# Kernel optimization log

Hardware: AMD Instinct MI355X
Metric: run time of the kernel (lower is better)

The kernel has to match this reference:

```python
import math
import jax, jax.numpy as jnp
from jax import lax
import numpy as np

D_MODEL = 1024
BATCH = 8
SEQ = 2048
DEPTH = 2

GRID_W = 64
CTX_LEN = 256
QBLOCK = 128
ROPE_BASE = 10000.0
EPS = 1e-6
RNN_WIDTH = D_MODEL
RNN_BLOCKS = 8
RNN_BLOCK_W = RNN_WIDTH // RNN_BLOCKS
CONV_W = 4
LRU_C = 8.0
MLA_HEADS = 16
MLA_Q_RANK = 3 * D_MODEL // 8
MLA_KV_RANK = D_MODEL // 4
MLA_NOPE = 64
MLA_ROPE = 32
MLA_V = 64
MLA_SCALE = (MLA_NOPE + MLA_ROPE) ** -0.5
DIFF_HEADS = 8
DIFF_HD = 64
DIFF_V = 2 * DIFF_HD
DIFF_SCALE = DIFF_HD ** -0.5
FFN_HIDDEN = -(-8 * D_MODEL // (3 * 256)) * 256
N_BRANCH = 3
IN_SPLITS = (RNN_WIDTH, RNN_WIDTH, MLA_Q_RANK, MLA_KV_RANK, MLA_ROPE,
             DIFF_HEADS * 2 * DIFF_HD, DIFF_HEADS * 2 * DIFF_HD, DIFF_HEADS * DIFF_V,
             N_BRANCH * D_MODEL)
IN_COLS = sum(IN_SPLITS)


def _rmsnorm(x, g):
    xf = x.astype(jnp.float32)
    y = xf * lax.rsqrt(jnp.mean(xf * xf, axis=-1, keepdims=True) + EPS)
    return (y * g.astype(jnp.float32)).astype(x.dtype)


def _split_cols(p, sizes):
    idx = np.cumsum(sizes)[:-1].tolist()
    return jnp.split(p, idx, axis=-1)


def _axial_rope_tables(T, rot_dim):
    rows = T // GRID_W
    row_ids = jnp.repeat(jnp.arange(rows, dtype=jnp.float32), GRID_W)
    col_ids = jnp.tile(jnp.arange(GRID_W, dtype=jnp.float32), rows)
    n = rot_dim // 4
    freqs = ROPE_BASE ** (-jnp.arange(n, dtype=jnp.float32) / n)
    ang = jnp.concatenate([row_ids[:, None] * freqs, col_ids[:, None] * freqs], axis=-1)
    return jnp.cos(ang), jnp.sin(ang)


def _apply_rope(x, cos, sin):
    shp = x.shape
    xf = x.astype(jnp.float32).reshape(shp[:-1] + (shp[-1] // 2, 2))
    bshape = (1, cos.shape[0]) + (1,) * (x.ndim - 3) + (cos.shape[1],)
    c = cos.reshape(bshape)
    s = sin.reshape(bshape)
    x1, x2 = xf[..., 0], xf[..., 1]
    out = jnp.stack([x1 * c - x2 * s, x1 * s + x2 * c], axis=-1)
    return out.reshape(shp).astype(x.dtype)


def _attention(q, k, v, mix_w, scale):
    B, Tq, M, H, dk = q.shape
    nb = Tq // QBLOCK
    qb = jnp.moveaxis(q.reshape(B, nb, QBLOCK, M, H, dk), 1, 0)
    w = mix_w.astype(jnp.float32)

    def block(qi):
        s = jnp.einsum('bqmhd,bkmhd->bmhqk', qi, k).astype(jnp.float32) * scale
        p = jnp.einsum('m,bmhqk->bhqk', w, jax.nn.softmax(s, axis=-1))
        return jnp.einsum('bhqk,bkhd->bqhd', p.astype(v.dtype), v)

    o = lax.map(block, qb)
    return jnp.moveaxis(o, 0, 1).reshape(B, Tq, H, v.shape[-1])


def _centred_dwconv(x, w, b):
    T = x.shape[1]
    left = CONV_W // 2
    xp = jnp.pad(x, ((0, 0), (left, CONV_W - 1 - left), (0, 0)))
    y = b + xp[:, 0:T] * w[0]
    for j in range(1, CONV_W):
        y = y + xp[:, j:j + T] * w[j]
    return y


def _lru_coeffs(x, wa, ba, wi, bi, lam):
    B, T, W = x.shape
    xb = x.reshape(B, T, RNN_BLOCKS, RNN_BLOCK_W)
    gr = jnp.einsum('btnc,rncd->rbtnd', xb, wa).reshape(2, B, T, W) + ba[:, None, None, :]
    gi = jnp.einsum('btnc,rncd->rbtnd', xb, wi).reshape(2, B, T, W) + bi[:, None, None, :]
    r = jax.nn.sigmoid(gr.astype(jnp.float32))
    i = jax.nn.sigmoid(gi.astype(jnp.float32))
    log_a = -LRU_C * r * jax.nn.softplus(-lam.astype(jnp.float32))[:, None, None, :]
    a = jnp.exp(log_a)
    b = jnp.sqrt(-jnp.expm1(2.0 * log_a)) * i * x.astype(jnp.float32)
    return a, b


def _scan_combine(e1, e2):
    a1, b1 = e1
    a2, b2 = e2
    return a1 * a2, a2 * b1 + b2


def _linear_scan(a, b, reverse, h0=None):
    a_cum, h = lax.associative_scan(_scan_combine, (a, b), reverse=reverse, axis=1)
    if h0 is not None:
        h = h + a_cum * h0[:, None, :]
    return h


def _mla_q(cq, lp, rope):
    B, T, _ = cq.shape
    q = (_rmsnorm(cq, lp['mla_qn_g']) @ lp['mla_w_uq']).reshape(B, T, MLA_HEADS, MLA_NOPE + MLA_ROPE)
    q = _rmsnorm(q, lp['mla_q_g'])
    if rope is not None:
        q = jnp.concatenate([q[..., :MLA_NOPE], _apply_rope(q[..., MLA_NOPE:], *rope)], axis=-1)
    return q[:, :, None]


def _mla_kv(ckv, kr, lp, rope):
    B, T, _ = ckv.shape
    kv = (_rmsnorm(ckv, lp['mla_kvn_g']) @ lp['mla_w_ukv']).reshape(B, T, MLA_HEADS, MLA_NOPE + MLA_V)
    k = jnp.concatenate([kv[..., :MLA_NOPE],
                         jnp.broadcast_to(kr[:, :, None, :], (B, T, MLA_HEADS, MLA_ROPE))], axis=-1)
    k = _rmsnorm(k, lp['mla_k_g'])
    if rope is not None:
        k = jnp.concatenate([k[..., :MLA_NOPE], _apply_rope(k[..., MLA_NOPE:], *rope)], axis=-1)
    return k[:, :, None], kv[..., MLA_NOPE:]


def _diff_qk(t, g, rope):
    B, T, _ = t.shape
    u = jnp.moveaxis(t.reshape(B, T, DIFF_HEADS, 2, DIFF_HD), 3, 2)
    u = _rmsnorm(u, g)
    if rope is not None:
        u = _apply_rope(u, *rope)
    return u


def _merge(y_a, rg, o_b, o_c, mg, lp, lam_init):
    B, T, _ = rg.shape
    br_a = (y_a.astype(rg.dtype) * jax.nn.gelu(rg)) @ lp['w_br_a']
    br_b = o_b.reshape(B, T, MLA_HEADS * MLA_V) @ lp['w_br_b']
    oc = _rmsnorm(o_c, lp['diff_subln_g']) * (1.0 - lam_init)
    br_c = oc.reshape(B, T, DIFF_HEADS * DIFF_V) @ lp['w_br_c']
    ga, gb, gc = jnp.split(jax.nn.sigmoid(mg), N_BRANCH, axis=-1)
    return (ga * br_a + gb * br_b + gc * br_c) @ lp['w_out']


def _ffn(h, lp):
    gate, up = jnp.split(h @ lp['w_ffn_in'], 2, axis=-1)
    return (jax.nn.silu(gate) * up) @ lp['w_ffn_out']


def _layer(x, xc, mod, mod_c, lp, rope_mla, rope_diff, lam_init, need_ctx):
    sh1, sc1, g1, sh2, sc2, g2 = jnp.split(mod, 6, axis=-1)
    csh1, csc1, cg1, csh2, csc2, cg2 = jnp.split(mod_c, 6, axis=-1)
    h = _rmsnorm(x, lp['norm1_g']) * (1.0 + sc1) + sh1
    hc = _rmsnorm(xc, lp['norm1_g']) * (1.0 + csc1) + csh1
    rx, rg, cq, ckv, kr, dq, dk, dv, mg = _split_cols(h @ lp['w_in'], IN_SPLITS)
    rxc, rgc, cqc, ckvc, krc, dqc, dkc, dvc, mgc = _split_cols(hc @ lp['w_in'], IN_SPLITS)
    B, T, _ = x.shape
    C = xc.shape[1]

    a, b = _lru_coeffs(_centred_dwconv(rx, lp['conv_w'], lp['conv_b']),
                       lp['lru_wa'], lp['lru_ba'], lp['lru_wi'], lp['lru_bi'], lp['lru_lambda'])
    ac, bc = _lru_coeffs(_centred_dwconv(rxc, lp['conv_w'], lp['conv_b']),
                         lp['lru_wa'], lp['lru_ba'], lp['lru_wi'], lp['lru_bi'], lp['lru_lambda'])
    hcf = _linear_scan(ac[0], bc[0], False)
    hcb = _linear_scan(ac[1], bc[1], True)
    y_a = _linear_scan(a[0], b[0], False, hcf[:, -1]) + _linear_scan(a[1], b[1], True, hcb[:, 0])

    k_l, v_l = _mla_kv(ckv, kr, lp, rope_mla)
    k_c, v_c = _mla_kv(ckvc, krc, lp, None)
    ones1 = jnp.ones((1,), jnp.float32)
    o_b = _attention(_mla_q(cq, lp, rope_mla), jnp.concatenate([k_l, k_c], axis=1),
                     jnp.concatenate([v_l, v_c], axis=1), ones1, MLA_SCALE)

    dl = lp['diff_lambda'].astype(jnp.float32)
    lam = jnp.exp(jnp.sum(dl[0] * dl[1])) - jnp.exp(jnp.sum(dl[2] * dl[3])) + lam_init
    wc = jnp.stack([jnp.ones((), jnp.float32), -lam])
    kd_l = _diff_qk(dk, lp['diff_k_g'], rope_diff)
    kd_c = _diff_qk(dkc, lp['diff_k_g'], None)
    vd_l = dv.reshape(B, T, DIFF_HEADS, DIFF_V)
    vd_c = dvc.reshape(B, C, DIFF_HEADS, DIFF_V)
    o_c = _attention(_diff_qk(dq, lp['diff_q_g'], rope_diff), jnp.concatenate([kd_l, kd_c], axis=1),
                     jnp.concatenate([vd_l, vd_c], axis=1), wc, DIFF_SCALE)

    x = x + g1 * _merge(y_a, rg, o_b, o_c, mg, lp, lam_init)
    x = x + g2 * _ffn(_rmsnorm(x, lp['norm2_g']) * (1.0 + sc2) + sh2, lp)

    if need_ctx:
        o_bc = _attention(_mla_q(cqc, lp, None), k_c, v_c, ones1, MLA_SCALE)
        o_cc = _attention(_diff_qk(dqc, lp['diff_q_g'], None), kd_c, vd_c, wc, DIFF_SCALE)
        xc = xc + cg1 * _merge(hcf + hcb, rgc, o_bc, o_cc, mgc, lp, lam_init)
        xc = xc + cg2 * _ffn(_rmsnorm(xc, lp['norm2_g']) * (1.0 + csc2) + csh2, lp)
    return x, xc


def setup_inputs(seed: int = 0) -> dict:
    key = jax.random.key(seed)
    ks = iter(jax.random.split(key, 40))
    L = DEPTH
    f32 = jnp.float32

    def nrm(shape, fan_in):
        return jax.random.normal(next(ks), shape, f32) * fan_in ** -0.5

    def gain(shape):
        return 1.0 + 0.02 * jax.random.normal(next(ks), shape, f32)

    def small(shape):
        return 0.01 * jax.random.normal(next(ks), shape, f32)

    u = jax.random.uniform(next(ks), (L, 2, RNN_WIDTH), f32, 0.9, 0.999)
    a0 = u ** (1.0 / LRU_C)
    lru_lambda = jnp.log(a0) - jnp.log1p(-a0)
    return {
        'x': jax.random.normal(next(ks), (BATCH, SEQ, D_MODEL), f32),
        'c': jax.random.normal(next(ks), (BATCH, D_MODEL), f32),
        'ctx': jax.random.normal(next(ks), (BATCH, CTX_LEN, D_MODEL), f32),
        'c_ctx': jax.random.normal(next(ks), (D_MODEL,), f32),
        'w_mod': nrm((L, D_MODEL, 6 * D_MODEL), D_MODEL),
        'b_mod': small((L, 6 * D_MODEL)),
        'norm1_g': gain((L, D_MODEL)),
        'norm2_g': gain((L, D_MODEL)),
        'w_in': nrm((L, D_MODEL, IN_COLS), D_MODEL),
        'conv_w': nrm((L, CONV_W, RNN_WIDTH), CONV_W),
        'conv_b': small((L, RNN_WIDTH)),
        'lru_wa': nrm((L, 2, RNN_BLOCKS, RNN_BLOCK_W, RNN_BLOCK_W), RNN_BLOCK_W),
        'lru_ba': small((L, 2, RNN_WIDTH)),
        'lru_wi': nrm((L, 2, RNN_BLOCKS, RNN_BLOCK_W, RNN_BLOCK_W), RNN_BLOCK_W),
        'lru_bi': small((L, 2, RNN_WIDTH)),
        'lru_lambda': lru_lambda,
        'mla_qn_g': gain((L, MLA_Q_RANK)),
        'mla_w_uq': nrm((L, MLA_Q_RANK, MLA_HEADS * (MLA_NOPE + MLA_ROPE)), MLA_Q_RANK),
        'mla_kvn_g': gain((L, MLA_KV_RANK)),
        'mla_w_ukv': nrm((L, MLA_KV_RANK, MLA_HEADS * (MLA_NOPE + MLA_V)), MLA_KV_RANK),
        'mla_q_g': gain((L, MLA_NOPE + MLA_ROPE)),
        'mla_k_g': gain((L, MLA_NOPE + MLA_ROPE)),
        'diff_q_g': gain((L, DIFF_HD)),
        'diff_k_g': gain((L, DIFF_HD)),
        'diff_lambda': 0.1 * jax.random.normal(next(ks), (L, 4, DIFF_HD), f32),
        'diff_subln_g': gain((L, DIFF_V)),
        'w_br_a': nrm((L, RNN_WIDTH, D_MODEL), RNN_WIDTH),
# ... rest of the reference not shown
```

## Files before the change

kernel.hip:

```cpp
#include <hip/hip_runtime.h>
#include <hip/hip_cooperative_groups.h>
#include <cstdio>
#include <cstdint>
namespace cg = cooperative_groups;

#ifndef ONE_LAUNCH
#define ONE_LAUNCH 1
#endif

typedef unsigned short bf16_t;
typedef short bf16x8 __attribute__((ext_vector_type(8)));
typedef float f32x4 __attribute__((ext_vector_type(4)));
typedef float f32x16 __attribute__((ext_vector_type(16)));
#define DI __device__ __forceinline__

constexpr int D = 1024, T = 2048, CT = 256, HB = 4;
constexpr int ML = HB * T;
constexpr int MC = HB * CT;
constexpr int MH = ML + MC;
constexpr int NKEY = T + CT;
constexpr int N1 = 5888;
constexpr int FH = 2816;
constexpr int INC = 8864;
constexpr float EPS = 1e-6f;
// ... 330 lines not shown
    gemm_core<4>(acc, H + (size_t)tm * 128 * 1024, 1024, W + (size_t)tn * 128 * 1024, 1024, 1024, lds);
    const int rowb = tm * 128 + wr * 64 + fr;
    if (tn < 8) {
      bf16_t* O = (bf16_t*)(P.ws + OFF_RX);
#pragma unroll
      for (int mi = 0; mi < 4; ++mi)
#pragma unroll
        for (int ni = 0; ni < 4; ++ni) store4bf(O + (size_t)(rowb + mi * 16) * 1024 + tn * 128 + wc * 64 + ni * 16 + fq * 4, acc[mi][ni]);
    } else if (tn < 16) {
      bf16_t* O = (bf16_t*)(P.ws + OFF_GRG);
#pragma unroll
      for (int mi = 0; mi < 4; ++mi)
#pragma unroll
        for (int ni = 0; ni < 4; ++ni) { f32x4 v = acc[mi][ni];
#pragma unroll
          for (int j = 0; j < 4; ++j) v[j] = geluf_(v[j]);
          store4bf(O + (size_t)(rowb + mi * 16) * 1024 + (tn - 8) * 128 + wc * 64 + ni * 16 + fq * 4, v); }
    } else if (tn < 22) {
      bf16_t* O = (bf16_t*)(P.ws + OFF_CQKV);
#pragma unroll
      for (int mi = 0; mi < 4; ++mi)
#pragma unroll
        for (int ni = 0; ni < 4; ++ni) store4bf(O + (size_t)(rowb + mi * 16) * 768 + (tn - 16) * 128 + wc * 64 + ni * 16 + fq * 4, acc[mi][ni]);
    } else if (tn < 38) {
      const int isk = tn >= 30; const int tl = isk ? tn - 30 : tn - 22;
      bf16_t* O = (bf16_t*)(P.ws + (isk ? OFF_DK : OFF_DQ));
      const float* g = (isk ? P.diff_k_g : P.diff_q_g) + l * 64;
#pragma unroll
      for (int mi = 0; mi < 4; ++mi) {
        const int row = rowb + mi * 16; const RowInfo ri = rowinfo(row);
        float ss = 0.f;
#pragma unroll
        for (int ni = 0; ni < 4; ++ni)
#pragma unroll
          for (int j = 0; j < 4; ++j) ss += acc[mi][ni][j] * acc[mi][ni][j];
        ss += __shfl_xor(ss, 16); ss += __shfl_xor(ss, 32);
        const float rstd = rsqrtf(ss * (1.0f / 64.0f) + EPS);
#pragma unroll
        for (int ni = 0; ni < 4; ++ni) {
          const int d0 = ni * 16 + fq * 4;
          const f32x4 gg = *(const f32x4*)(g + d0);
          f32x4 y;
#pragma unroll
          for (int j = 0; j < 4; ++j) y[j] = acc[mi][ni][j] * rstd * gg[j];
          if (!ri.isctx) {
            const int pi = d0 >> 1;
            const float c0 = RDc[ri.t * 32 + pi], s0 = RDs[ri.t * 32 + pi], c1 = RDc[ri.t * 32 + pi + 1], s1 = RDs[ri.t * 32 + pi + 1];
            const float a0 = y[0] * c0 - y[1] * s0, a1 = y[0] * s0 + y[1] * c0, a2 = y[2] * c1 - y[3] * s1, a3 = y[2] * s1 + y[3] * c1;
            y = (f32x4){a0, a1, a2, a3};
          }
          store4bf(O + (size_t)row * 1024 + tl * 128 + wc * 64 + d0, y);
        }
      }
    } else {
      bf16_t* O = (bf16_t*)(P.ws + OFF_DVT);
      const int h = tn - 38;
#pragma unroll
      for (int mi = 0; mi < 4; ++mi) {
        const int row = rowb + mi * 16; const RowInfo ri = rowinfo(row);
        const int pos = keypos(ri.isctx ? 2048 + ri.t : ri.t);
        bf16_t* ob = O + ((size_t)(ri.bl * 8 + h) * 128) * NKEY + pos;
#pragma unroll
        for (int ni = 0; ni < 4; ++ni)
#pragma unroll
          for (int j = 0; j < 4; ++j) ob[(size_t)(wc * 64 + ni * 16 + fq * 4 + j) * NKEY] = f2bf(acc[mi][ni][j]);
      }
    }
  }
}

template <int CTRL> DI float dppf(float old, float v) { return __int_as_float(__builtin_amdgcn_update_dpp(__float_as_int(old), __float_as_int(v), CTRL, 0xf, 0xf, false)); }
template <int R> DI void row_scan(float& a, float& b) {
  constexpr int B0 = R == 0 ? 0x110 : 0x100;
  { const float ap = dppf<B0 + 1>(1.0f, a), bp = dppf<B0 + 1>(0.0f, b); b = a * bp + b; a = a * ap; }
  { const float ap = dppf<B0 + 2>(1.0f, a), bp = dppf<B0 + 2>(0.0f, b); b = a * bp + b; a = a * ap; }
  { const float ap = dppf<B0 + 4>(1.0f, a), bp = dppf<B0 + 4>(0.0f, b); b = a * bp + b; a = a * ap; }
  { const float ap = dppf<B0 + 8>(1.0f, a), bp = dppf<B0 + 8>(0.0f, b); b = a * bp + b; a = a * ap; }
}
DI void conv_items(const Params& P, int l, int item0, int nitems) {
  const bf16_t* RX = (const bf16_t*)(P.ws + OFF_RX);
  bf16_t* XV = (bf16_t*)(P.ws + OFF_XCV);
  const int it = item0 + tidx();
  if (it >= nitems) return;
  const int row0 = (it >> 7) * 8, ch = (it & 127) * 8;
  const RowInfo ri = rowinfo(row0); const int Tseq = ri.isctx ? 256 : 2048;
  uint4 tv[11];
#pragma unroll
  for (int i = 0; i < 11; ++i) {
    const int tt = ri.t + i - 2; const bool ok = tt >= 0 && tt < Tseq;
    const uint4 v = *(const uint4*)(RX + (size_t)(row0 + (ok ? i - 2 : 0)) * 1024 + ch);
    tv[i] = ok ? v : make_uint4(0u, 0u, 0u, 0u);
  }
  float cwf[4][8], bias[8];
#pragma unroll
  for (int e = 0; e < 8; ++e) bias[e] = P.conv_b[l * 1024 + ch + e];
#pragma unroll
  for (int j = 0; j < 4; ++j)
#pragma unroll
    for (int e = 0; e < 8; ++e) cwf[j][e] = P.conv_w[((size_t)l * 4 + j) * 1024 + ch + e];
#pragma unroll
  for (int o = 0; o < 8; ++o) {
    float a8[8];
#pragma unroll
    for (int e = 0; e < 8; ++e) a8[e] = bias[e];
#pragma unroll
    for (int j = 0; j < 4; ++j) {
      const unsigned w[4] = {tv[o + j].x, tv[o + j].y, tv[o + j].z, tv[o + j].w};
#pragma unroll
      for (int e = 0; e < 4; ++e) { a8[2 * e] += lo2f(w[e]) * cwf[j][2 * e]; a8[2 * e + 1] += hi2f(w[e]) * cwf[j][2 * e + 1]; }
    }
    uint4 ov; ov.x = pack2(a8[0], a8[1]); ov.y = pack2(a8[2], a8[3]); ov.z = pack2(a8[4], a8[5]); ov.w = pack2(a8[6], a8[7]);
    *(uint4*)(XV + (size_t)(row0 + o) * 1024 + ch) = ov;
  }
}

template <int R>
DI void lru_seq_step(const Params& P, int l, int row0, int blk, int q4, bool need_out, float (&hcar)[4], const char* As, const char* Wsb, char* lds, int next_row0, bool has_next) {
  const int tid = tidx(), lane = tid & 63, wid = tid >> 6, wr = wid >> 1, wc = wid & 1, fr = lane & 15, fq = lane >> 4;
  float2* XW = (float2*)(lds + LDS_SEG);
  const int chq = wc * 16 + fq * 4, chg = blk * 128 + q4 * 32 + chq;
  bf16_t* TMP = (bf16_t*)(P.ws + OFF_RX);
  bf16_t* GRG = (bf16_t*)(P.ws + OFF_GRG);
  uint2 pf[4], pg[4];
  if (R == 1 && need_out) {
#pragma unroll
    for (int mi = 0; mi < 4; ++mi) { const size_t o = (size_t)(row0 + wr * 64 + mi * 16 + fr) * 1024 + chg; pf[mi] = *(const uint2*)(TMP + o); pg[mi] = *(const uint2*)(GRG + o); }
  }
  asm volatile("s_waitcnt vmcnt(0)" ::: "memory");
  __syncthreads();
  f32x4 acc[4][2]; zero_acc<2>(acc);
#pragma unroll
  for (int ks = 0; ks < 4; ++ks) {
    bf16x8 bfr[4], afr[2];
#pragma unroll
    for (int mi = 0; mi < 4; ++mi) bfr[mi] = *(const bf16x8*)(As + (wr * 64 + mi * 16 + fr) * 256 + (((ks * 4 + fq) ^ fr) * 16));
#pragma unroll
    for (int ni = 0; ni < 2; ++ni) afr[ni] = *(const bf16x8*)(Wsb + (wc * 32 + ni * 16 + fr) * 256 + (((ks * 4 + fq) ^ fr) * 16));
#pragma unroll
    for (int mi = 0; mi < 4; ++mi)
#pragma unroll
      for (int ni = 0; ni < 2; ++ni) acc[mi][ni] = __builtin_amdgcn_mfma_f32_16x16x32_bf16(afr[ni], bfr[mi], acc[mi][ni], 0, 0, 0);
  }
  float xcv[4][4];
#pragma unroll
  for (int mi = 0; mi < 4; ++mi) {
    const int tok = wr * 64 + mi * 16 + fr;
    const uint2 x2 = *(const uint2*)(As + tok * 256 + (((q4 * 4 + wc * 2 + (fq >> 1)) ^ fr) * 16) + (fq & 1) * 8);
    xcv[mi][0] = lo2f(x2.x); xcv[mi][1] = hi2f(x2.x); xcv[mi][2] = lo2f(x2.y); xcv[mi][3] = hi2f(x2.y);
  }
  float spl[4], bav[4], biv[4];
  {
    const f32x4* PRM = (const f32x4*)(lds + LDS_SEG + 1024);
#pragma unroll
    for (int j = 0; j < 4; ++j) { const f32x4 pv = PRM[R * 32 + chq + j]; spl[j] = pv[0]; bav[j] = pv[1]; biv[j] = pv[2]; }
  }
  asm volatile("s_waitcnt lgkmcnt(0)" ::: "memory");
  __syncthreads();
  if (has_next) {
    const bf16_t* XV = (const bf16_t*)(P.ws + OFF_XCV);
    const int wbase = __builtin_amdgcn_readfirstlane(wid) * 1024;
    const int xrow = tid >> 4, xsrc = (tid & 15) ^ (xrow & 15);
#pragma unroll
    for (int i = 0; i < 8; ++i) GLDS16(XV + (size_t)(next_row0 + xrow + 16 * i) * 1024 + blk * 128 + xsrc * 8, (char*)As + wbase + i * 4096);
  }
  float av[4][4], bv[4][4];
#pragma unroll
  for (int mi = 0; mi < 4; ++mi)
#pragma unroll
    for (int j = 0; j < 4; ++j) {
      const float sr = __builtin_amdgcn_rcpf(1.0f + __expf(-(acc[mi][0][j] + bav[j]))), si = __builtin_amdgcn_rcpf(1.0f + __expf(-(acc[mi][1][j] + biv[j])));
      const float la = -8.0f * sr * spl[j];
      const float a = __expf(la);
      av[mi][j] = a; bv[mi][j] = __builtin_amdgcn_sqrtf(fmaxf(0.f, 1.0f - a * a)) * si * xcv[mi][j];
    }
  const int endlane = (lane & ~15) | (R == 0 ? 15 : 0);
  float Ac[4][4], Bc[4][4], Aw[4], Bw[4];
#pragma unroll
  for (int j = 0; j < 4; ++j) { Aw[j] = 1.f; Bw[j] = 0.f; }
#pragma unroll
  for (int m = 0; m < 4; ++m) {
    const int mi = R == 0 ? m : 3 - m;
#pragma unroll
    for (int j = 0; j < 4; ++j) {
      row_scan<R>(av[mi][j], bv[mi][j]);
      const float At = __shfl(av[mi][j], endlane), Bt = __shfl(bv[mi][j], endlane);
      Ac[mi][j] = Aw[j]; Bc[mi][j] = Bw[j];
      Bw[j] = At * Bw[j] + Bt; Aw[j] = At * Aw[j];
    }
  }
  if (fr == 0) {
#pragma unroll
    for (int j = 0; j < 4; ++j) XW[wr * 32 + chq + j] = make_float2(Aw[j], Bw[j]);
  }
  asm volatile("s_waitcnt lgkmcnt(0)" ::: "memory");
  __builtin_amdgcn_s_barrier();
  asm volatile("" ::: "memory");
  const int first = R == 0 ? 0 : 1;
#pragma unroll
  for (int j = 0; j < 4; ++j) {
    const float2 e0 = XW[first * 32 + chq + j], e1 = XW[(1 - first) * 32 + chq + j];
    const float hw = (wr == first) ? hcar[j] : e0.x * hcar[j] + e0.y;
    float hout[4];
#pragma unroll
    for (int mi = 0; mi < 4; ++mi) { const float hb = Ac[mi][j] * hw + Bc[mi][j]; hout[mi] = av[mi][j] * hb + bv[mi][j]; }
#pragma unroll
    for (int mi = 0; mi < 4; ++mi) av[mi][j] = hout[mi];
    hcar[j] = e1.x * (e0.x * hcar[j] + e0.y) + e1.y;
  }
  if (need_out) {
#pragma unroll
    for (int mi = 0; mi < 4; ++mi) {
      const size_t o = (size_t)(row0 + wr * 64 + mi * 16 + fr) * 1024 + chg;
      if (R == 0) { store4bf(TMP + o, (f32x4){av[mi][0], av[mi][1], av[mi][2], av[mi][3]}); }
      else {
        const f32x4 y = {(av[mi][0] + lo2f(pf[mi].x)) * lo2f(pg[mi].x), (av[mi][1] + hi2f(pf[mi].x)) * hi2f(pg[mi].x),
                         (av[mi][2] + lo2f(pf[mi].y)) * lo2f(pg[mi].y), (av[mi][3] + hi2f(pf[mi].y)) * hi2f(pg[mi].y)};
        store4bf(GRG + o, y);
      }
    }
  }
}
DI void lru_seq_unit(const Params& P, int l, int u, char* lds) {
  const int tid = tidx(), wid = tid >> 6;
  const int bl = u >> 5, blk = (u >> 2) & 7, q4 = u & 3;
  const bf16_t* WL = (const bf16_t*)(P.ws + OFF_WLRU);
  const bf16_t* XV = (const bf16_t*)(P.ws + OFF_XCV);
  char* As = lds;
  char* Wb = lds + 32768;
  __syncthreads();
  const int wbase = __builtin_amdgcn_readfirstlane(wid) * 1024;
  {
    const int wrow = tid >> 4, wsrc = (tid & 15) ^ (wrow & 15);
#pragma unroll
    for (int r = 0; r < 2; ++r) {
      const bf16_t* ws_ = WL + (size_t)(blk * 512 + r * 256 + q4 * 64 + wrow) * 128 + wsrc * 8;
#pragma unroll
      for (int i = 0; i < 4; ++i) GLDS16(ws_ + (size_t)(16 * i) * 128, Wb + r * 16384 + wbase + i * 4096);
    }
    if (tid < 64) {
      const int r = tid >> 5, c = tid & 31, ch = blk * 128 + q4 * 32 + c;
      const float lm = P.lru_lambda[(l * 2 + r) * 1024 + ch];
      const float sp_ = (lm > 15.f) ? __expf(-lm) : log1pf(__expf(-lm));
      ((f32x4*)(lds + LDS_SEG + 1024))[tid] = (f32x4){sp_, P.lru_ba[(l * 2 + r) * 1024 + ch], P.lru_bi[(l * 2 + r) * 1024 + ch], 0.f};
    }
    const int xrow = tid >> 4, xsrc = (tid & 15) ^ (xrow & 15);
    const int r0 = ML + bl * 256;
#pragma unroll
    for (int i = 0; i < 8; ++i) GLDS16(XV + (size_t)(r0 + xrow + 16 * i) * 1024 + blk * 128 + xsrc * 8, As + wbase + i * 4096);
  }
  const bool ctx_out = (l == 0);
  float hcar[4] = {0.f, 0.f, 0.f, 0.f};
  for (int s = 0; s < 18; ++s) {
    const int row0 = s < 2 ? ML + bl * 256 + s * 128 : bl * 2048 + (s - 2) * 128;
    const int sn = s + 1;
    const int nrow0 = sn < 18 ? (sn < 2 ? ML + bl * 256 + sn * 128 : bl * 2048 + (sn - 2) * 128) : ML + bl * 256 + 128;
    lru_seq_step<0>(P, l, row0, blk, q4, s >= 2 || ctx_out, hcar, As, Wb, lds, nrow0, true);
  }
#pragma unroll
  for (int j = 0; j < 4; ++j) hcar[j] = 0.f;
  for (int s = 0; s < 18; ++s) {
    const int row0 = s < 2 ? ML + bl * 256 + (1 - s) * 128 : bl * 2048 + (15 - (s - 2)) * 128;
    const int sn = s + 1;
    const int nrow0 = sn < 2 ? ML + bl * 256 + (1 - sn) * 128 : bl * 2048 + (15 - (sn - 2)) * 128;
    lru_seq_step<1>(P, l, row0, blk, q4, s >= 2 || ctx_out, hcar, As, Wb + 16384, lds, nrow0, sn < 18);
  }
  asm volatile("s_waitcnt vmcnt(0)" ::: "memory");
  __syncthreads();
}

DI void pc_phase(const Params& P, int l, int half, char* lds) {
  const int tid = tidx(), lane = tid & 63, wid = tid >> 6, wr = wid >> 1, wc = wid & 1, fr = lane & 15, fq = lane >> 4;
  constexpr int MT = MH / 128;
  constexpr int NU_LRU = (MH / 8) * 128 / 256, NU_UQ = MT * 12, NU_UKV = MT * 16;
  const bf16_t* CQKV = (const bf16_t*)(P.ws + OFF_CQKV);
  const float* rs = (const float*)(lds + LDS_RS);
  const float* RMc = (const float*)(P.ws + OFF_RM); const float* RMs = RMc + 2048 * 16;
  for (int u = blockIdx.x; u < NU_LRU + NU_UQ + NU_UKV; u += gridDim.x) {
    if (u < NU_LRU) { conv_items(P, l, u * 256, (MH / 8) * 128); continue; }
    if (u < NU_LRU + NU_UQ) {
      const int v = u - NU_LRU, tn = v / MT, tm = v % MT;
      const bf16_t* A = CQKV + (size_t)tm * 128 * 768;
      __syncthreads();
      row_rstd_table<384>(A, 768, lds);
      f32x4 acc[4][4]; zero_acc<4>(acc);
      gemm_core<4>(acc, A, 768, (const bf16_t*)(P.ws + OFF_WUQ) + (size_t)tn * 128 * 384, 384, 384, lds);
      bf16_t* O = (bf16_t*)(P.ws + OFF_QM);
#pragma unroll
      for (int mi = 0; mi < 4; ++mi) {
        const int rl = wr * 64 + mi * 16 + fr; const float s = rs[rl];
#pragma unroll
        for (int ni = 0; ni < 4; ++ni) store4bf(O + (size_t)(tm * 128 + rl) * 1536 + tn * 128 + wc * 64 + ni * 16 + fq * 4, acc[mi][ni] * s);
      }
    } else {
      const int v = u - NU_LRU - NU_UQ, h = v / MT, tm = v % MT;
      const bf16_t* A = CQKV + (size_t)tm * 128 * 768 + 384;
      __syncthreads();
      row_rstd_table<256>(A, 768, lds);
      f32x4 acc[4][4]; zero_acc<4>(acc);
      gemm_core<4>(acc, A, 768, (const bf16_t*)(P.ws + OFF_WUKV) + (size_t)h * 128 * 256, 256, 256, lds);
      if (wc == 0) {
        bf16_t* O = (bf16_t*)(P.ws + OFF_KM);
        const float* kg = P.mla_k_g + l * 96;
#pragma unroll
        for (int mi = 0; mi < 4; ++mi) {
          const int rl = wr * 64 + mi * 16 + fr, row = tm * 128 + rl; const float s = rs[rl]; const RowInfo ri = rowinfo(row);
          const uint4 kr = *(const uint4*)(CQKV + (size_t)row * 768 + 640 + fq * 8);
          float k8[8] = {lo2f(kr.x), hi2f(kr.x), lo2f(kr.y), hi2f(kr.y), lo2f(kr.z), hi2f(kr.z), lo2f(kr.w), hi2f(kr.w)};
          float ss = 0.f;
#pragma unroll
          for (int e = 0; e < 8; ++e) ss += k8[e] * k8[e];
          f32x4 vv[4];
#pragma unroll
          for (int ni = 0; ni < 4; ++ni) { vv[ni] = acc[mi][ni] * s;
#pragma unroll
            for (int j = 0; j < 4; ++j) ss += vv[ni][j] * vv[ni][j]; }
          ss += __shfl_xor(ss, 16); ss += __shfl_xor(ss, 32);
          const float rstd = rsqrtf(ss * (1.0f / 96.0f) + EPS);
          bf16_t* orow = O + (size_t)row * 1536 + h * 96;
#pragma unroll
          for (int ni = 0; ni < 4; ++ni) { const int d0 = ni * 16 + fq * 4; const f32x4 gg = *(const f32x4*)(kg + d0); store4bf(orow + d0, vv[ni] * rstd * gg); }
#pragma unroll
          for (int e = 0; e < 8; ++e) k8[e] *= rstd * kg[64 + fq * 8 + e];
          if (!ri.isctx) {
#pragma unroll
            for (int e = 0; e < 4; ++e) {
              const int pi = fq * 4 + e; const float c = RMc[ri.t * 16 + pi], sn = RMs[ri.t * 16 + pi];
              const float x1 = k8[2 * e], x2 = k8[2 * e + 1]; k8[2 * e] = x1 * c - x2 * sn; k8[2 * e + 1] = x1 * sn + x2 * c;
            }
          }
          uint4 o; o.x = pack2(k8[0], k8[1]); o.y = pack2(k8[2], k8[3]); o.z = pack2(k8[4], k8[5]); o.w = pack2(k8[6], k8[7]);
          *(uint4*)(orow + 64 + fq * 8) = o;
        }
      } else {
        bf16_t* O = (bf16_t*)(P.ws + OFF_VMT);
#pragma unroll
        for (int mi = 0; mi < 4; ++mi) {
          const int rl = wr * 64 + mi * 16 + fr, row = tm * 128 + rl; const float s = rs[rl]; const RowInfo ri = rowinfo(row);
          const int pos = keypos(ri.isctx ? 2048 + ri.t : ri.t);
          bf16_t* ob = O + ((size_t)(ri.bl * 16 + h) * 64) * NKEY + pos;
#pragma unroll
          for (int ni = 0; ni < 4; ++ni)
#pragma unroll
            for (int j = 0; j < 4; ++j) ob[(size_t)(ni * 16 + fq * 4 + j) * NKEY] = f2bf(acc[mi][ni][j] * s);
        }
      }
    }
  }
}

struct QFrag { bf16x8 f0, f1, f2, f3, f4, f5; };
template <int KS> DI bf16x8 mla_qfrag(uint4 v, float rstd, const float* qg, int hh, int isctx, int t, const float* RMc, const float* RMs, float qscale) {
  float q[8] = {lo2f(v.x), hi2f(v.x), lo2f(v.y), hi2f(v.y), lo2f(v.z), hi2f(v.z), lo2f(v.w), hi2f(v.w)};
#pragma unroll
  for (int e = 0; e < 8; ++e) q[e] *= rstd * qg[KS * 16 + hh * 8 + e];
  if constexpr (KS >= 4) {
#pragma unroll
    for (int e = 0; e < 4; ++e) {
      const int pi = (KS - 4) * 8 + hh * 4 + e; const float c = isctx ? 1.0f : RMc[t * 16 + pi], sn = isctx ? 0.0f : RMs[t * 16 + pi];
      const float x1 = q[2 * e], x2 = q[2 * e + 1]; q[2 * e] = x1 * c - x2 * sn; q[2 * e + 1] = x1 * sn + x2 * c;
    }
  }
// ... 185 lines not shown
        const f32x4 v = {O[b][4 * g] * rstd * gg[0], O[b][4 * g + 1] * rstd * gg[1], O[b][4 * g + 2] * rstd * gg[2], O[b][4 * g + 3] * rstd * gg[3]};
        store4bf(qp + dv0, v);
      }
  }
}

DI void pd_phase(const Params& P, int l, int half, int ph, char* lds) {
  const int nq_ctx = (l == 0) ? 2 : 0;
  const int n_dl = HB * 8 * 16, n_lru = HB * 8 * 4, n_ml = HB * 16 * 16, n_dc = HB * 8 * nq_ctx, n_mc = HB * 16 * nq_ctx;
  const int tot = n_dl + n_lru + n_ml + n_dc + n_mc;
  unsigned* ctr = (unsigned*)(P.ws + OFF_CTR) + ph * 8;
  volatile int* slot = (volatile int*)(lds + LDS_BAR + 8);
  const int myx = (int)((unsigned)__builtin_amdgcn_s_getreg((3 << 11) | 20) & 7u);
  for (;;) {
    __syncthreads();
    if (threadIdx.x == 0) {
      int got = -1;
      for (int y = 0; y < 8 && got < 0; ++y) {
        const int xx = (myx + y) & 7;
        const int i = (int)__hip_atomic_fetch_add(ctr + xx, 1u, __ATOMIC_RELAXED, __HIP_MEMORY_SCOPE_AGENT);
        const int uu = i * 8 + xx;
        if (uu < tot) got = uu;
      }
      *slot = got;
    }
    __syncthreads();
    const int u = *slot;
    if (u < 0) break;
    int v = u, kind, bl = 0, h = 0, qt = 0;
    if (v < n_dl) { kind = 0; const int x = v & 7, s = (v >> 3) & 63, rnd = v >> 9; const int g = x + 8 * ((s >> 4) + 4 * rnd); qt = s & 15; bl = g >> 3; h = g & 7; }
    else if ((v -= n_dl) < n_lru) { kind = 2; }
    else if ((v -= n_lru) < n_ml) { kind = 1; const int x = v & 7, s = (v >> 3) & 63, rnd = v >> 9; const int g = x + 8 * ((s >> 4) + 4 * rnd); qt = s & 15; bl = g >> 4; h = g & 15; }
    else if ((v -= n_ml) < n_dc) { kind = 0; bl = v >> 4; h = (v >> 1) & 7; qt = 16 + (v & 1); }
    else { v -= n_dc; kind = 1; bl = v >> 5; h = (v >> 1) & 15; qt = 16 + (v & 1); }
#ifndef NO_DIFF
    if (kind == 0) diff_unit(P, l, bl, h, qt, lds);
#endif
#ifndef NO_MLA
    if (kind == 1) mla_unit(P, l, bl, h, qt, lds);
#endif
#ifndef NO_LRUF
    if (kind == 2) lru_seq_unit(P, l, v, lds);
#endif
  }
}

DI void merge_phase(const Params& P, int l, int half, int MT, char* lds) {
  const int tid = tidx(), lane = tid & 63, wid = tid >> 6, wr = wid >> 1, wc = wid & 1, fr = lane & 15, fq = lane >> 4;
  const bf16_t* H = (const bf16_t*)(P.ws + OFF_HBF);
  bf16_t* Z = (bf16_t*)(P.ws + OFF_RX);
  for (int u = blockIdx.x; u < MT * 16; u += gridDim.x) {
    const int tn = u / MT, tm = u % MT, n0 = tn * 64;
    f32x4 z[4][2]; zero_acc<2>(z);
#pragma unroll 1
    for (int br = 0; br < 3; ++br) {
      const bf16_t* Ab = (const bf16_t*)(P.ws + (br == 0 ? OFF_GRG : br == 1 ? OFF_OB : OFF_DQ));
      const bf16_t* Wb = (const bf16_t*)(P.ws + OFF_WBRA + (size_t)br * (OFF_WBRB - OFF_WBRA));
      f32x4 g[4][2]; zero_acc<2>(g);
      gemm_core<2>(g, H + (size_t)tm * 128 * 1024, 1024, (const bf16_t*)(P.ws + OFF_WMG) + (size_t)(br * 1024 + n0) * 1024, 1024, 1024, lds);
#pragma unroll
      for (int mi = 0; mi < 4; ++mi)
#pragma unroll
        for (int ni = 0; ni < 2; ++ni)
#pragma unroll
          for (int j = 0; j < 4; ++j) g[mi][ni][j] = sigmoidf_(g[mi][ni][j]);
      f32x4 v[4][2]; zero_acc<2>(v);
      gemm_core<2>(v, Ab + (size_t)tm * 128 * 1024, 1024, Wb + (size_t)n0 * 1024, 1024, 1024, lds);
#pragma unroll
      for (int mi = 0; mi < 4; ++mi)
#pragma unroll
        for (int ni = 0; ni < 2; ++ni) z[mi][ni] += g[mi][ni] * v[mi][ni];
    }
#pragma unroll
    for (int mi = 0; mi < 4; ++mi)
#pragma unroll
      for (int ni = 0; ni < 2; ++ni) store4bf(Z + (size_t)(tm * 128 + wr * 64 + mi * 16 + fr) * 1024 + n0 + wc * 32 + ni * 16 + fq * 4, z[mi][ni]);
  }
}

DI void resid_gemm_phase(const Params& P, int l, int half_, int MT, const bf16_t* A, int K, const bf16_t* W, int goff, bool src_is_input, char* lds, int rph = 0) {
  const int tid = tidx(), lane = tid & 63, wid = tid >> 6, wr = wid >> 1, wc = wid & 1, fr = lane & 15, fq = lane >> 4;
  const float* MOD = (const float*)(P.ws + OFF_MOD) + (size_t)l * 9 * 6144 + goff;
  for (int u = blockIdx.x; u < MT * 16; u += gridDim.x) {
    const int tn = u / MT, tm = u % MT, n0 = tn * 64;
    f32x4 acc[4][2]; zero_acc<2>(acc);
    gemm_core<2>(acc, A + (size_t)tm * 128 * K, K, W + (size_t)n0 * K, K, K, lds);
#pragma unroll
    for (int mi = 0; mi < 4; ++mi) {
      const int grow = tm * 128 + wr * 64 + mi * 16 + fr;
      const int half = rph ? grow / rph : half_, row = rph ? grow % rph : grow; const RowInfo ri = rowinfo(row);
      const float* md = MOD + (size_t)(ri.isctx ? 8 : half * HB + ri.bl) * 6144;
      float* dst = resid_ptr(P, half, row);
      const float* src = src_is_input ? input_ptr(P, half, row) : dst;
#pragma unroll
      for (int ni = 0; ni < 2; ++ni) {
        const int c0 = n0 + wc * 32 + ni * 16 + fq * 4;
        const f32x4 gt = *(const f32x4*)(md + c0), sv = *(const f32x4*)(src + c0);
        *(f32x4*)(dst + c0) = sv + gt * acc[mi][ni];
      }
    }
  }
}

DI void ffn_in_phase(const Params& P, int l, int half, int MT, char* lds) {
  const int tid = tidx(), lane = tid & 63, wid = tid >> 6, wr = wid >> 1, wc = wid & 1, fr = lane & 15, fq = lane >> 4;
  const bf16_t* H = (const bf16_t*)(P.ws + OFF_HBF);
  bf16_t* HH = (bf16_t*)(P.ws + OFF_DQ);
  for (int u = blockIdx.x; u < MT * 44; u += gridDim.x) {
    const int tn = u / MT, tm = u % MT;
    f32x4 acc[4][4]; zero_acc<4>(acc);
    gemm_core<4>(acc, H + (size_t)tm * 128 * 1024, 1024, (const bf16_t*)(P.ws + OFF_WFI) + (size_t)tn * 128 * 1024, 1024, 1024, lds);
#pragma unroll
    for (int mi = 0; mi < 4; ++mi) {
      const int row = tm * 128 + wr * 64 + mi * 16 + fr;
#pragma unroll
      for (int q = 0; q < 2; ++q) {
        f32x4 v;
#pragma unroll
        for (int j = 0; j < 4; ++j) v[j] = siluf_(acc[mi][2 * q][j]) * acc[mi][2 * q + 1][j];
        store4bf(HH + (size_t)row * FH + tn * 64 + (wc * 2 + q) * 16 + fq * 4, v);
      }
    }
  }
}

#define XB_TMO      128
#define XB_XCNT(j)  (256  + 64 * (j))
#define XB_XSUB(j)  (1280 + 64 * (j))
#define XB_XGEN(j)  (2304 + 64 * (j))
#define XB_TOP      3328
#define XB_TOPGEN   3392
#define XCD_BAR_WORDS 3456
#define XB_SPIN_CAP (1u << 20)
#define LAS __attribute__((address_space(3)))
DI unsigned xb_ld(unsigned* p) { return __hip_atomic_load(p, __ATOMIC_RELAXED, __HIP_MEMORY_SCOPE_AGENT); }
DI unsigned xb_add(unsigned* p, unsigned v) { return __hip_atomic_fetch_add(p, v, __ATOMIC_RELAXED, __HIP_MEMORY_SCOPE_AGENT); }
DI unsigned xb_xcc_id() { return (unsigned)__builtin_amdgcn_s_getreg((3 << 11) | 20) & 0xFu; }
#define XB_SPIN(cond, bar) do { unsigned _sp = 0; while (cond) { __builtin_amdgcn_s_sleep(1); \
    if ((++_sp & 255u) == 0u) { if (xb_ld(&(bar)[XB_TMO])) break; if (_sp > XB_SPIN_CAP) { atomicAdd(&(bar)[XB_TMO], 1u); break; } } } } while (0)
struct XcdBarrier { unsigned* bar; unsigned x; volatile LAS unsigned* st; };
DI XcdBarrier xcd_barrier_post(unsigned* bar, volatile LAS unsigned* st) {
  XcdBarrier b; b.bar = bar; b.x = xb_xcc_id(); b.st = st;
  if (threadIdx.x == 0) (void)xb_add(&bar[XB_XCNT(b.x)], 1u);
  return b;
}
DI void xcd_barrier_complete(unsigned* bar, unsigned x, unsigned& nloc, unsigned& nx) {
  const unsigned G = gridDim.x * gridDim.y * gridDim.z;
  unsigned sum, cnt, mine, sp = 0u;
  for (;;) {
    sum = 0u; cnt = 0u; mine = 0u;
#pragma unroll
    for (unsigned j = 0; j < 16; ++j) { const unsigned c = xb_ld(&bar[XB_XCNT(j)]); sum += c; cnt += (c > 0u) ? 1u : 0u; mine = (j == x) ? c : mine; }
    if (sum == G) break;
    __builtin_amdgcn_s_sleep(1);
    if ((++sp & 255u) == 0u) { if (xb_ld(&bar[XB_TMO])) break; if (sp > XB_SPIN_CAP) { atomicAdd(&bar[XB_TMO], 1u); break; } }
  }
  nloc = mine > 0u ? mine : 1u; nx = cnt > 0u ? cnt : 1u;
}
DI void xcd_barrier(const XcdBarrier& b) {
  asm volatile("s_waitcnt vmcnt(0)" ::: "memory");
  __syncthreads();
  if (threadIdx.x == 0) {
    unsigned* bar = b.bar;
    __builtin_amdgcn_s_waitcnt(0);
    unsigned nloc = b.st[0], nx = b.st[1];
    if (nloc == 0u) { xcd_barrier_complete(bar, b.x, nloc, nx); b.st[0] = nloc; b.st[1] = nx; }
    const unsigned old = xb_add(&bar[XB_XSUB(b.x)], 1u);
// ... 85 lines not shown
```

Measured before the change: 4.658 ms.

## Give conv one output row per thread and swizzle residual GEMM tile order

The depthwise causal conv now computes one output row per thread, loading 4 input rows instead of 11 rows to produce 8 outputs. This multiplies the work items by 8, spreading the conv across more blocks in exchange for more redundant input loads. The residual GEMM phase also remaps its work index so that groups of 8 M-tiles iterate over all 16 N-tiles together, aiming for better cache reuse of A and W. The remap assumes MT is a multiple of 8.

```diff
diff --git a/kernel.hip b/kernel.hip
--- a/kernel.hip
+++ b/kernel.hip
@@ -436,36 +436,24 @@
   bf16_t* XV = (bf16_t*)(P.ws + OFF_XCV);
   const int it = item0 + tidx();
   if (it >= nitems) return;
-  const int row0 = (it >> 7) * 8, ch = (it & 127) * 8;
-  const RowInfo ri = rowinfo(row0); const int Tseq = ri.isctx ? 256 : 2048;
-  uint4 tv[11];
-#pragma unroll
-  for (int i = 0; i < 11; ++i) {
-    const int tt = ri.t + i - 2; const bool ok = tt >= 0 && tt < Tseq;
-    const uint4 v = *(const uint4*)(RX + (size_t)(row0 + (ok ? i - 2 : 0)) * 1024 + ch);
-    tv[i] = ok ? v : make_uint4(0u, 0u, 0u, 0u);
-  }
-  float cwf[4][8], bias[8];
-#pragma unroll
-  for (int e = 0; e < 8; ++e) bias[e] = P.conv_b[l * 1024 + ch + e];
-#pragma unroll
-  for (int j = 0; j < 4; ++j)
-#pragma unroll
-    for (int e = 0; e < 8; ++e) cwf[j][e] = P.conv_w[((size_t)l * 4 + j) * 1024 + ch + e];
-#pragma unroll
-  for (int o = 0; o < 8; ++o) {
-    float a8[8];
-#pragma unroll
-    for (int e = 0; e < 8; ++e) a8[e] = bias[e];
-#pragma unroll
-    for (int j = 0; j < 4; ++j) {
-      const unsigned w[4] = {tv[o + j].x, tv[o + j].y, tv[o + j].z, tv[o + j].w};
-#pragma unroll
-      for (int e = 0; e < 4; ++e) { a8[2 * e] += lo2f(w[e]) * cwf[j][2 * e]; a8[2 * e + 1] += hi2f(w[e]) * cwf[j][2 * e + 1]; }
-    }
-    uint4 ov; ov.x = pack2(a8[0], a8[1]); ov.y = pack2(a8[2], a8[3]); ov.z = pack2(a8[4], a8[5]); ov.w = pack2(a8[6], a8[7]);
-    *(uint4*)(XV + (size_t)(row0 + o) * 1024 + ch) = ov;
-  }
+  const int row = it >> 7, ch = (it & 127) * 8;
+  const RowInfo ri = rowinfo(row); const int Tseq = ri.isctx ? 256 : 2048;
+  uint4 tv[4];
+#pragma unroll
+  for (int j = 0; j < 4; ++j) { const int tt = ri.t + j - 2; const bool ok = tt >= 0 && tt < Tseq; tv[j] = *(const uint4*)(RX + (size_t)(row + (ok ? j - 2 : 0)) * 1024 + ch); }
+  float a8[8];
+#pragma unroll
+  for (int e = 0; e < 8; ++e) a8[e] = P.conv_b[l * 1024 + ch + e];
+#pragma unroll
+  for (int j = 0; j < 4; ++j) {
+    const int tt = ri.t + j - 2; const float msk = (tt >= 0 && tt < Tseq) ? 1.0f : 0.0f;
+    const float* cw = P.conv_w + ((size_t)l * 4 + j) * 1024 + ch;
+    const unsigned w[4] = {tv[j].x, tv[j].y, tv[j].z, tv[j].w};
+#pragma unroll
+    for (int e = 0; e < 4; ++e) { a8[2 * e] += lo2f(w[e]) * (cw[2 * e] * msk); a8[2 * e + 1] += hi2f(w[e]) * (cw[2 * e + 1] * msk); }
+  }
+  uint4 o; o.x = pack2(a8[0], a8[1]); o.y = pack2(a8[2], a8[3]); o.z = pack2(a8[4], a8[5]); o.w = pack2(a8[6], a8[7]);
+  *(uint4*)(XV + (size_t)row * 1024 + ch) = o;
 }
 
 template <int R>
@@ -625,12 +613,12 @@
 DI void pc_phase(const Params& P, int l, int half, char* lds) {
   const int tid = tidx(), lane = tid & 63, wid = tid >> 6, wr = wid >> 1, wc = wid & 1, fr = lane & 15, fq = lane >> 4;
   constexpr int MT = MH / 128;
-  constexpr int NU_LRU = (MH / 8) * 128 / 256, NU_UQ = MT * 12, NU_UKV = MT * 16;
+  constexpr int NU_LRU = MH * 128 / 256, NU_UQ = MT * 12, NU_UKV = MT * 16;
   const bf16_t* CQKV = (const bf16_t*)(P.ws + OFF_CQKV);
   const float* rs = (const float*)(lds + LDS_RS);
   const float* RMc = (const float*)(P.ws + OFF_RM); const float* RMs = RMc + 2048 * 16;
   for (int u = blockIdx.x; u < NU_LRU + NU_UQ + NU_UKV; u += gridDim.x) {
-    if (u < NU_LRU) { conv_items(P, l, u * 256, (MH / 8) * 128); continue; }
+    if (u < NU_LRU) { conv_items(P, l, u * 256, MH * 128); continue; }
     if (u < NU_LRU + NU_UQ) {
       const int v = u - NU_LRU, tn = v / MT, tm = v % MT;
       const bf16_t* A = CQKV + (size_t)tm * 128 * 768;
@@ -982,7 +970,7 @@
   const int tid = tidx(), lane = tid & 63, wid = tid >> 6, wr = wid >> 1, wc = wid & 1, fr = lane & 15, fq = lane >> 4;
   const float* MOD = (const float*)(P.ws + OFF_MOD) + (size_t)l * 9 * 6144 + goff;
   for (int u = blockIdx.x; u < MT * 16; u += gridDim.x) {
-    const int tn = u / MT, tm = u % MT, n0 = tn * 64;
+    const int L_ = u >> 3, tm = (u & 7) + 8 * (L_ >> 4), tn = L_ & 15, n0 = tn * 64;
     f32x4 acc[4][2]; zero_acc<2>(acc);
     gemm_core<2>(acc, A + (size_t)tm * 128 * K, K, W + (size_t)n0 * K, K, K, lds);
 #pragma unroll
```

Result: no change. 4.633 ms (-0.5%).
